# Kernel tuning notes

Hardware: AMD Instinct MI355X
Metric: run time of the kernel (lower is better)

## Reference

```python
import math
import jax
import jax.numpy as jnp
from jax import lax


D_MODEL = 1024
BATCH = 8
SEQ = 2048
DEPTH = 4

GRID_W = 64
CTX_LEN = 256
Q_BLOCK = 128
HEAD_DIM = 64
ROPE_BASE = 10000.0
EPS = 1e-6
D_MIX = D_MODEL
GROUP_WIDTH = D_MIX // 4
D_FF = 4 * D_MODEL

SSD_HEAD_DIM = 64
SSD_HEADS = GROUP_WIDTH // SSD_HEAD_DIM
SSD_INNER = SSD_HEADS * SSD_HEAD_DIM
SSD_GROUPS = 2
SSD_STATE = 64
SSD_CONV = 3
SSD_CHUNK = 128
SSD_CONV_CH = SSD_INNER + 2 * SSD_GROUPS * SSD_STATE
SSD_COLS = SSD_INNER + SSD_CONV_CH + 2 * SSD_HEADS

DIFF_V_DIM = HEAD_DIM
DIFF_HEADS = GROUP_WIDTH // DIFF_V_DIM
DIFF_QK_DIM = DIFF_V_DIM // 2
DIFF_WIDTH = DIFF_HEADS * DIFF_V_DIM
DIFF_COLS = 4 * DIFF_HEADS * DIFF_QK_DIM + DIFF_HEADS * DIFF_V_DIM

GQA_HEADS = GROUP_WIDTH // HEAD_DIM
GQA_KV_HEADS = GQA_HEADS // 2
GQA_COLS = (GQA_HEADS + 2 * GQA_KV_HEADS) * HEAD_DIM

MLA_V_DIM = HEAD_DIM
MLA_HEADS = GROUP_WIDTH // MLA_V_DIM
MLA_NOPE = HEAD_DIM
MLA_ROPE = HEAD_DIM // 2
MLA_Q_LORA = 3 * GROUP_WIDTH // 4
MLA_KV_LORA = GROUP_WIDTH // 2
MLA_COLS = MLA_Q_LORA + MLA_KV_LORA + MLA_ROPE

IN_COLS = SSD_COLS + DIFF_COLS + GQA_COLS + MLA_COLS
COL_SPLITS = (SSD_COLS, SSD_COLS + DIFF_COLS, SSD_COLS + DIFF_COLS + GQA_COLS)


def rmsnorm(x, g):
    xf = x.astype(jnp.float32)
    y = xf * lax.rsqrt(jnp.mean(xf * xf, axis=-1, keepdims=True) + EPS)
    return (y * g.astype(jnp.float32)).astype(x.dtype)


def modulate(h, shift, scale):
    return h * (1.0 + scale) + shift


def squared_relu_mlp(h, w1, w2):
    return jnp.square(jax.nn.relu(h @ w1)) @ w2


def axial_rope(seq, rot_dim):
    rows = seq // GRID_W
    row = jnp.repeat(jnp.arange(rows), GRID_W).astype(jnp.float32)
    col = jnp.tile(jnp.arange(GRID_W), rows).astype(jnp.float32)
    n_freq = rot_dim // 4
    inv = ROPE_BASE ** (-jnp.arange(n_freq, dtype=jnp.float32) / n_freq)
    ang = jnp.concatenate([row[:, None] * inv, col[:, None] * inv], axis=-1)
    return jnp.cos(ang), jnp.sin(ang)


def apply_rope(x, cos, sin):
    half = x.shape[-1] // 2
    x1, x2 = x[..., :half], x[..., half:]
    c = cos.astype(x.dtype)
    s = sin.astype(x.dtype)
    return jnp.concatenate([x1 * c - x2 * s, x1 * s + x2 * c], axis=-1)


def attn_probs(q, k, scale):
    s = jnp.einsum('bkgqd,bktd->bkgqt', q, k).astype(jnp.float32) * scale
    return jax.nn.softmax(s, axis=-1)


def softmax_attention(q, k, v, scale):
    p = attn_probs(q, k, scale).astype(v.dtype)
    return jnp.einsum('bkgqt,bktd->bkgqd', p, v)


def differential_attention(q1, q2, k1, k2, v, lam, scale):
    p = attn_probs(q1, k1, scale) - lam * attn_probs(q2, k2, scale)
    return jnp.einsum('bkgqt,bktd->bkgqd', p.astype(v.dtype), v)


def sweep_query_blocks(fn, *qs):
    b, kh, g, s, _ = qs[0].shape
    nb = s // Q_BLOCK
    blocks = tuple(jnp.moveaxis(q.reshape(b, kh, g, nb, Q_BLOCK, q.shape[-1]), 3, 0) for q in qs)
    out = lax.map(lambda blk: fn(*blk), blocks)
    return jnp.moveaxis(out, 0, 3).reshape(b, kh, g, s, out.shape[-1])


def centred_depthwise_conv(x, w, b):
    k = w.shape[-1]
    rhs = jnp.transpose(w)[:, None, :].astype(x.dtype)
    y = lax.conv_general_dilated(x, rhs, window_strides=(1,), padding=[((k - 1) // 2, k // 2)],
                                 dimension_numbers=('NWC', 'WIO', 'NWC'), feature_group_count=x.shape[-1])
    return y + b.astype(x.dtype)


def seq_flip(t, d):
    return jnp.flip(t, axis=1) if d else t


def segsum_exp(a_cs):
    n = a_cs.shape[-1]
    diff = a_cs[..., :, None] - a_cs[..., None, :]
    mask = jnp.tril(jnp.ones((n, n), dtype=bool))
    return jnp.where(mask, jnp.exp(jnp.where(mask, diff, 0.0)), 0.0)


def ssd_chunked_scan(x, a, bm, cm, h0):
    b, s, h, p = x.shape
    n = bm.shape[-1]
    nc = s // SSD_CHUNK
    xc = x.reshape(b, nc, SSD_CHUNK, h, p)
    bc = bm.reshape(b, nc, SSD_CHUNK, h, n)
    cc = cm.reshape(b, nc, SSD_CHUNK, h, n)
    a_cs = jnp.cumsum(jnp.moveaxis(a.reshape(b, nc, SSD_CHUNK, h), -1, 1), axis=-1)
    scores = jnp.einsum('bclhn,bcshn->bhcls', cc, bc) * segsum_exp(a_cs)
    y_diag = jnp.einsum('bhcls,bcshp->bclhp', scores, xc)
    to_end = jnp.exp(a_cs[..., -1:] - a_cs)
    chunk_states = jnp.einsum('bclhn,bhcl,bclhp->bchpn', bc, to_end, xc)
    chunk_decay = jnp.exp(a_cs[..., -1])

    def step(h_prev, inp):
        st, dec = inp
        return h_prev * dec[..., None, None] + st, h_prev

    h_final, h_starts = lax.scan(step, h0, (jnp.moveaxis(chunk_states, 1, 0), jnp.moveaxis(chunk_decay, -1, 0)))
    h_starts = jnp.moveaxis(h_starts, 0, 1)
    y_off = jnp.einsum('bclhn,bchpn,bhcl->bclhp', cc, h_starts, jnp.exp(a_cs))
    return (y_diag + y_off).reshape(b, s, h, p), h_final


def ssd_mixer(u, uc, conv_w, conv_b, dt_bias, a_log, d_skip, norm_g, with_ctx):
    a_neg = -jnp.exp(a_log.astype(jnp.float32))
    d_skip = d_skip.astype(jnp.float32)

    def prep(v):
        bsz, s = v.shape[:2]
        z, xbc, dt = jnp.split(v, [SSD_INNER, SSD_INNER + SSD_CONV_CH], axis=-1)
        xbc = jax.nn.silu(centred_depthwise_conv(xbc, conv_w, conv_b)).astype(jnp.float32)
        xs, bm, cm = jnp.split(xbc, [SSD_INNER, SSD_INNER + SSD_GROUPS * SSD_STATE], axis=-1)
        rep = SSD_HEADS // SSD_GROUPS
        xs = xs.reshape(bsz, s, SSD_HEADS, SSD_HEAD_DIM)
        bm = jnp.repeat(bm.reshape(bsz, s, SSD_GROUPS, SSD_STATE), rep, axis=2)
        cm = jnp.repeat(cm.reshape(bsz, s, SSD_GROUPS, SSD_STATE), rep, axis=2)
        dt = jax.nn.softplus(dt.astype(jnp.float32).reshape(bsz, s, 2, SSD_HEADS) + dt_bias.astype(jnp.float32))
        return z, xs, bm, cm, dt

    z, xs, bm, cm, dt = prep(u)
    zc, xsc, bmc, cmc, dtc = prep(uc)
    bsz = u.shape[0]
    y = jnp.zeros_like(xs)
    yc = jnp.zeros_like(xsc)
    for d in range(2):
        h0 = jnp.zeros((bsz, SSD_HEADS, SSD_HEAD_DIM, SSD_STATE), jnp.float32)
        ycd, h_ctx = ssd_chunked_scan(seq_flip(xsc * dtc[:, :, d, :, None], d), seq_flip(dtc[:, :, d] * a_neg[d], d),
                                      seq_flip(bmc, d), seq_flip(cmc, d), h0)
        yld, _ = ssd_chunked_scan(seq_flip(xs * dt[:, :, d, :, None], d), seq_flip(dt[:, :, d] * a_neg[d], d),
                                  seq_flip(bm, d), seq_flip(cm, d), h_ctx)
        y = y + seq_flip(yld, d) + d_skip[d][:, None] * xs
        if with_ctx:
            yc = yc + seq_flip(ycd, d) + d_skip[d][:, None] * xsc

    def finish(yy, zz):
        b_, s_ = yy.shape[:2]
        gated = yy.reshape(b_, s_, SSD_INNER) * jax.nn.silu(zz.astype(jnp.float32))
        return rmsnorm(gated, norm_g).astype(zz.dtype)

    return finish(y, z), (finish(yc, zc) if with_ctx else None)


def diff_mixer(u, uc, lam_params, norm_g, lam_init, rope, with_ctx):
    qk_cols = 2 * DIFF_HEADS * DIFF_QK_DIM

    def prep(v, positional, need_q):
        bsz, s = v.shape[:2]
        q, k, val = jnp.split(v, [qk_cols, 2 * qk_cols], axis=-1)
        k = k.reshape(bsz, s, DIFF_HEADS, 2, DIFF_QK_DIM).transpose(3, 0, 2, 1, 4)
        q = q.reshape(bsz, s, DIFF_HEADS, 2, DIFF_QK_DIM).transpose(3, 0, 2, 1, 4) if need_q else None
        if positional:
            q = apply_rope(q, *rope)
            k = apply_rope(k, *rope)
        val = val.reshape(bsz, s, DIFF_HEADS, DIFF_V_DIM).transpose(0, 2, 1, 3)
        return q, k, val

    q, k, v = prep(u, True, True)
    qc, kc, vc = prep(uc, False, with_ctx)
    lp = lam_params.astype(jnp.float32)
    lam = jnp.exp(jnp.sum(lp[0] * lp[1])) - jnp.exp(jnp.sum(lp[2] * lp[3])) + lam_init
    scale = DIFF_QK_DIM ** -0.5
    k_all = jnp.concatenate([kc, k], axis=-2)
    v_all = jnp.concatenate([vc, v], axis=-2)

    def core(q1, q2):
        return differential_attention(q1, q2, k_all[0], k_all[1], v_all, lam, scale)

    def finish(o):
        o = rmsnorm(o, norm_g) * (1.0 - lam_init)
        return o.transpose(0, 2, 1, 3).reshape(o.shape[0], o.shape[2], DIFF_WIDTH)

    y = finish(sweep_query_blocks(core, q[0][:, :, None], q[1][:, :, None])[:, :, 0])
    yc = None
    if with_ctx:
        yc = finish(differential_attention(qc[0][:, :, None], qc[1][:, :, None], kc[0], kc[1], vc, lam, scale)[:, :, 0])
    return y, yc


def gqa_mixer(u, uc, q_norm, k_norm, rope, with_ctx):
    grp = GQA_HEADS // GQA_KV_HEADS

    def prep(v, positional, need_q):
        bsz, s = v.shape[:2]
        q, k, val = jnp.split(v, [GQA_HEADS * HEAD_DIM, (GQA_HEADS + GQA_KV_HEADS) * HEAD_DIM], axis=-1)
        k = rmsnorm(k.reshape(bsz, s, GQA_KV_HEADS, HEAD_DIM), k_norm).transpose(0, 2, 1, 3)
        val = val.reshape(bsz, s, GQA_KV_HEADS, HEAD_DIM).transpose(0, 2, 1, 3)
        q = rmsnorm(q.reshape(bsz, s, GQA_KV_HEADS, grp, HEAD_DIM), q_norm).transpose(0, 2, 3, 1, 4) if need_q else None
        if positional:
            q = apply_rope(q, *rope)
            k = apply_rope(k, *rope)
        return q, k, val

    q, k, v = prep(u, True, True)
    qc, kc, vc = prep(uc, False, with_ctx)
    scale = HEAD_DIM ** -0.5
    k_all = jnp.concatenate([kc, k], axis=-2)
    v_all = jnp.concatenate([vc, v], axis=-2)

    def finish(o):
        return o.transpose(0, 3, 1, 2, 4).reshape(o.shape[0], o.shape[3], GQA_HEADS * HEAD_DIM)

    y = finish(sweep_query_blocks(lambda qb: softmax_attention(qb, k_all, v_all, scale), q))
    yc = finish(softmax_attention(qc, kc, vc, scale)) if with_ctx else None
    return y, yc


def mla_mixer(u, uc, q_norm, kv_norm, w_uq, w_ukv, rope, with_ctx):
    def prep(v, positional, need_q):
        bsz, s = v.shape[:2]
# ... rest of the reference not shown
```

## Files before the change

### kernel.hip

```cpp
#include <hip/hip_runtime.h>
#include <hip/hip_cooperative_groups.h>
#include <stdint.h>
#include <cstdio>
namespace cg = cooperative_groups;

typedef unsigned short bf16_t;
typedef short bf16x8 __attribute__((ext_vector_type(8)));
typedef short s16x4 __attribute__((ext_vector_type(4)));
typedef float f32x16 __attribute__((ext_vector_type(16)));
typedef float f32x4 __attribute__((ext_vector_type(4)));
typedef float f32x2 __attribute__((ext_vector_type(2)));
typedef unsigned u32x4 __attribute__((ext_vector_type(4)));
typedef unsigned u32x2 __attribute__((ext_vector_type(2)));
typedef __bf16 bf2_t __attribute__((ext_vector_type(2)));

#define DI __device__ __forceinline__
#define MFMA32(a, b, c) __builtin_amdgcn_mfma_f32_32x32x16_bf16((a), (b), (c), 0, 0, 0)

constexpr int DM = 1024, NB = 8, SEQ = 2048, DEPTH = 4, CT = 256, TT = 2304;
constexpr int MROWS = NB * SEQ, CROWS = NB * CT, ROWS = MROWS + CROWS;
constexpr int INC = 2408, INP = 2432, INPW = 2560, DFF = 4096;
constexpr float EPS = 1e-6f;
constexpr float LOG2E = 1.4426950408889634f;
constexpr int U_Z = 0, U_X = 256, U_B = 512, U_C = 640, U_DT = 768;
// ... 642 lines not shown
DI void attn_core(const bf16_t* __restrict__ Qb, const bf16_t* __restrict__ Kb, const bf16_t* __restrict__ Vt, int q0, int ntiles,
                  f32x16 (&O)[2], float& lsum, char* smem) {
  const int tid = otid_full(), lane = tid & 63, wave = tid >> 6, l31 = lane & 31, hi = lane >> 5;
  constexpr int KS = DQK / 16, KROW = DQK + 8, KCH = DQK / 8;
  constexpr int KBYTES = 64 * KROW * 2, BUFB = KBYTES + 9216;
  constexpr int NK = 64 * KCH, NKC = (NK + NTHREADS - 1) / NTHREADS;
  static_assert(2 * BUFB <= 49152, "attention LDS");
  bf16x8 qf[KS];
#pragma unroll
  for (int ks = 0; ks < KS; ++ks) qf[ks] = *(const bf16x8*)(Qb + (size_t)(q0 + wave * 32 + l31) * DQK + ks * 16 + hi * 8);
  float mrun = -1e30f; lsum = 0.f; O[0] = zero16(); O[1] = zero16();
  const bf16_t* kg[NKC]; int kl[NKC]; bool kok[NKC];
#pragma unroll
  for (int i = 0; i < NKC; ++i) {
    const int c = tid + NTHREADS * i, key = c / KCH, kc = c % KCH;
    kok[i] = c < NK;
    kg[i] = Kb + (size_t)key * DQK + kc * 8;
    kl[i] = (key * KROW + kc * 8) * 2;
  }
  const bf16_t* vg; int vl;
  { const int dv = tid >> 3, kc = tid & 7; vg = Vt + (size_t)dv * TT + kc * 8; vl = KBYTES + (dv * 72 + kc * 8) * 2; }
  u32x4 rk[NKC], rv;
#pragma unroll
  for (int i = 0; i < NKC; ++i) if (kok[i]) rk[i] = *(const u32x4*)(kg[i]);
  rv = *(const u32x4*)(vg);
#pragma unroll
  for (int i = 0; i < NKC; ++i) if (kok[i]) *(u32x4*)(smem + kl[i]) = rk[i];
  *(u32x4*)(smem + vl) = rv;
  __syncthreads();
  for (int kt = 0; kt < ntiles; ++kt) {
    const int cur = kt & 1; const bool more = kt + 1 < ntiles;
    if (more) {
#pragma unroll
      for (int i = 0; i < NKC; ++i) if (kok[i]) rk[i] = *(const u32x4*)(kg[i] + (size_t)(kt + 1) * 64 * DQK);
      rv = *(const u32x4*)(vg + (kt + 1) * 64);
    }
    const char* sb = smem + cur * BUFB;
    f32x16 s[2];
#pragma unroll
    for (int kb = 0; kb < 2; ++kb) {
      s[kb] = zero16();
      const char* kr = sb + ((kb * 32 + l31) * KROW + hi * 8) * 2;
#pragma unroll
      for (int ks = 0; ks < KS; ++ks) s[kb] = MFMA32(*(const bf16x8*)(kr + ks * 32), qf[ks], s[kb]);
    }
    float mx = s[0][0];
#pragma unroll
    for (int r = 0; r < 16; ++r) { mx = fmaxf(mx, s[0][r]); mx = fmaxf(mx, s[1][r]); }
    mx = fmaxf(mx, __shfl_xor(mx, 32));
    const float mnew = fmaxf(mrun, mx);
    const float alpha = __builtin_amdgcn_exp2f(mrun - mnew);
    mrun = mnew;
    float rs = 0.f;
#pragma unroll
    for (int kb = 0; kb < 2; ++kb)
#pragma unroll
      for (int r = 0; r < 16; ++r) { const float e = __builtin_amdgcn_exp2f(s[kb][r] - mnew); s[kb][r] = e; rs += e; }
    lsum = lsum * alpha + rs;
    O[0] *= alpha; O[1] *= alpha;
#pragma unroll
    for (int s4 = 0; s4 < 4; ++s4) {
      const int kb = s4 >> 1, hf = (s4 & 1) * 8;
      const bf16x8 pb = pack8(s[kb][hf + 0], s[kb][hf + 1], s[kb][hf + 2], s[kb][hf + 3], s[kb][hf + 4], s[kb][hf + 5], s[kb][hf + 6], s[kb][hf + 7]);
#pragma unroll
      for (int dvb = 0; dvb < 2; ++dvb) {
        const char* vr = sb + KBYTES + ((dvb * 32 + l31) * 72 + s4 * 16 + hi * 4) * 2;
        const s16x4 lo = *(const s16x4*)vr, h4 = *(const s16x4*)(vr + 16);
        const bf16x8 a = __builtin_shufflevector(lo, h4, 0, 1, 2, 3, 4, 5, 6, 7);
        O[dvb] = MFMA32(a, pb, O[dvb]);
      }
    }
    if (more) {
      char* db = smem + (cur ^ 1) * BUFB;
#pragma unroll
      for (int i = 0; i < NKC; ++i) if (kok[i]) *(u32x4*)(db + kl[i]) = rk[i];
      *(u32x4*)(db + vl) = rv;
    }
    __syncthreads();
  }
  lsum += __shfl_xor(lsum, 32);
}

DI void attn_unit(const Params& p, int layer, int b, int kind, int head, int qb, char* smem) {
  const int tid_ = otid_full(); const int lane = tid_ & 63, wave = tid_ >> 6, l31 = lane & 31, hi = lane >> 5;
  const int q0 = qb * 256;
  const int ntiles = qb == 0 ? 4 : 36;
  bf16_t* Y = (bf16_t*)(p.ws + OFF_Y);
  const int pos = q0 + wave * 32 + l31;
  bf16_t* yrow = Y + (size_t)hrow_of(b, pos) * DM;
  f32x16 O[2]; float ls;
  if (kind == 1) {
    attn_core<32>((const bf16_t*)(p.ws + OFF_QD) + ((size_t)b * 8 + head * 2) * TT * 32, (const bf16_t*)(p.ws + OFF_KD) + ((size_t)b * 8 + head * 2) * TT * 32,
                  (const bf16_t*)(p.ws + OFF_VTD) + ((size_t)b * 4 + head) * 64 * TT, q0, ntiles, O, ls, smem);
    float* st = (float*)(smem + 49152) + tid_;
    {
      const float i0 = 1.f / ls;
#pragma unroll
      for (int dvb = 0; dvb < 2; ++dvb)
#pragma unroll
        for (int r = 0; r < 16; ++r) st[(dvb * 16 + r) * NTHREADS] = O[dvb][r] * i0;
    }
    __syncthreads();
    attn_core<32>((const bf16_t*)(p.ws + OFF_QD) + ((size_t)b * 8 + head * 2 + 1) * TT * 32, (const bf16_t*)(p.ws + OFF_KD) + ((size_t)b * 8 + head * 2 + 1) * TT * 32,
                  (const bf16_t*)(p.ws + OFF_VTD) + ((size_t)b * 4 + head) * 64 * TT, q0, ntiles, O, ls, smem);
    const float* misc = (const float*)(p.ws + OFF_MISC);
    const float lam = misc[128 + layer], li = misc[136 + layer];
    const float i1 = lam / ls;
    float ss = 0.f;
#pragma unroll
    for (int dvb = 0; dvb < 2; ++dvb)
#pragma unroll
      for (int r = 0; r < 16; ++r) { const float o = st[(dvb * 16 + r) * NTHREADS] - O[dvb][r] * i1; O[dvb][r] = o; ss += o * o; }
    ss += __shfl_xor(ss, 32);
    const float rstd = rsqrtf(ss * (1.f / 64.f) + EPS) * (1.f - li);
    const float* g = p.in[I_DNG] + layer * 64;
#pragma unroll
    for (int dvb = 0; dvb < 2; ++dvb)
#pragma unroll
      for (int r4 = 0; r4 < 4; ++r4) {
        const int dv = dvb * 32 + 8 * r4 + 4 * hi;
        const f32x4 gv = *(const f32x4*)(g + dv);
        u32x2 w; w.x = pk_bf16(O[dvb][4 * r4] * rstd * gv[0], O[dvb][4 * r4 + 1] * rstd * gv[1]);
        w.y = pk_bf16(O[dvb][4 * r4 + 2] * rstd * gv[2], O[dvb][4 * r4 + 3] * rstd * gv[3]);
        *(u32x2*)(yrow + 256 + head * 64 + dv) = w;
      }
  } else {
    int ycol;
    if (kind == 2) {
      attn_core<64>((const bf16_t*)(p.ws + OFF_QG) + ((size_t)b * 4 + head) * TT * 64, (const bf16_t*)(p.ws + OFF_KG) + ((size_t)b * 2 + (head >> 1)) * TT * 64,
                    (const bf16_t*)(p.ws + OFF_VTG) + ((size_t)b * 2 + (head >> 1)) * 64 * TT, q0, ntiles, O, ls, smem);
      ycol = 512 + head * 64;
    } else {
      attn_core<96>((const bf16_t*)(p.ws + OFF_QM) + ((size_t)b * 4 + head) * TT * 96, (const bf16_t*)(p.ws + OFF_KM) + ((size_t)b * 4 + head) * TT * 96,
                    (const bf16_t*)(p.ws + OFF_VTM) + ((size_t)b * 4 + head) * 64 * TT, q0, ntiles, O, ls, smem);
      ycol = 768 + head * 64;
    }
    const float inv = 1.f / ls;
#pragma unroll
    for (int dvb = 0; dvb < 2; ++dvb)
#pragma unroll
      for (int r4 = 0; r4 < 4; ++r4) {
        const int dv = dvb * 32 + 8 * r4 + 4 * hi;
        u32x2 w; w.x = pk_bf16(O[dvb][4 * r4] * inv, O[dvb][4 * r4 + 1] * inv); w.y = pk_bf16(O[dvb][4 * r4 + 2] * inv, O[dvb][4 * r4 + 3] * inv);
        *(u32x2*)(yrow + ycol + dv) = w;
      }
  }
}

DI void ssd_chunk(const Params& p, int layer, int item, char* smem) {
  const int tid = otid(), lane = tid & 63, wave = tid >> 6, l31 = lane & 31, hi = lane >> 5;
  const int pi = wave >> 1, li = wave & 1;
  const int ck = item % 36, r_ = item / 36, d = r_ & 1, g = (r_ >> 1) & 1, b = r_ >> 2, h = 2 * g + half_id(), chain = (b * 4 + h) * 2 + d;
  const bf16_t* U = (const bf16_t*)(p.ws + OFF_U);
  float* Yssd = (float*)(p.ws + OFF_XN) + (size_t)d * ROWS * 256;
  bf16_t* sXT = (bf16_t*)smem;
  bf16_t* sB = (bf16_t*)(smem + 9216);
  bf16_t* sC = (bf16_t*)(smem + 18432);
  bf16_t* sBT = (bf16_t*)(smem + 27648);
  float* scs = (float*)(smem + 46080);
  float* sdt = (float*)(smem + 46336);
  float* sW = (float*)(smem + 46592);
  const bool isctx = ck < 4;
  const int Len = isctx ? CT : SEQ, base = isctx ? (MROWS + b * CT) : (b * SEQ), kl = isctx ? ck : ck - 4;
  if (tid < 192) {
    const int cc = tid >> 6, e = tid & 63;
    const int ch = cc == 0 ? (h * 64 + e) : (cc == 1 ? 256 + g * 64 + e : 384 + g * 64 + e);
    const float* cw = p.in[I_CONVW] + ((size_t)layer * 512 + ch) * 3;
    sW[tid * 4 + 0] = cw[0]; sW[tid * 4 + 1] = cw[1]; sW[tid * 4 + 2] = cw[2]; sW[tid * 4 + 3] = p.in[I_CONVB][layer * 512 + ch];
  }
  if (wave == 1) {
    const float dtb = p.in[I_DTB][layer * 8 + d * 4 + h];
    const float aneg = -expf(p.in[I_ALOG][layer * 8 + d * 4 + h]);
    const int posj = kl * 64 + lane, t = d ? (Len - 1 - posj) : posj;
    const float raw = bf2f(U[(size_t)(base + t) * INP + U_DT + d * 4 + h]) + dtb;
    const float e_ = __expf(-fabsf(raw));
    const float dtv = fmaxf(raw, 0.f) + (e_ < 0.03f ? e_ * (1.f - e_ * (0.5f - e_ * 0.33333334f)) : __logf(1.f + e_));
    float c = dtv * aneg;
#pragma unroll
    for (int o = 1; o < 64; o <<= 1) { const float tv = __shfl_up(c, o); if (lane >= o) c += tv; }
    sdt[lane] = dtv; scs[lane] = c;
    ((float*)(p.ws + OFF_ECL))[(size_t)(d * 4 + h) * ROWS + base + t] = __expf(c);
    if (lane == 63) ((float*)(p.ws + OFF_DEC))[chain * 36 + ck] = __expf(c);
  }
  __syncthreads();
  const float c63 = scs[63];
  const bool wrC = ((h & 1) == 0) && (d == 0);
  bf16_t* CB = (bf16_t*)(p.ws + OFF_CB);
#pragma unroll 2
  for (int i = 0; i < 6; ++i) {
    const int task = tid + 256 * i, j = task / 24, cc = task % 24;
    const int posj = kl * 64 + j, t = d ? (Len - 1 - posj) : posj;
    const int grp = cc >> 3, c8 = (cc & 7) * 8;
    const int ucol = grp == 0 ? (U_X + h * 64 + c8) : (grp == 1 ? U_B + g * 64 + c8 : U_C + g * 64 + c8);
    const bf16_t* up = U + (size_t)(base + t) * INP + ucol;
    const u32x4 z4 = {0u, 0u, 0u, 0u};
    const u32x4 vm = (t > 0) ? *(const u32x4*)(up - INP) : z4;
    const u32x4 v0 = *(const u32x4*)up;
    const u32x4 vp = (t < Len - 1) ? *(const u32x4*)(up + INP) : z4;
    float o[8];
#pragma unroll
    for (int e2 = 0; e2 < 4; ++e2) {
      const unsigned wm_ = e2 == 0 ? vm.x : e2 == 1 ? vm.y : e2 == 2 ? vm.z : vm.w;
      const unsigned w0_ = e2 == 0 ? v0.x : e2 == 1 ? v0.y : e2 == 2 ? v0.z : v0.w;
      const unsigned wp_ = e2 == 0 ? vp.x : e2 == 1 ? vp.y : e2 == 2 ? vp.z : vp.w;
      const f32x4 wa = *(const f32x4*)(sW + (grp * 64 + c8 + 2 * e2) * 4), wb = *(const f32x4*)(sW + (grp * 64 + c8 + 2 * e2 + 1) * 4);
      o[2 * e2] = silu_f(wa[0] * bflo(wm_) + wa[1] * bflo(w0_) + wa[2] * bflo(wp_) + wa[3]);
      o[2 * e2 + 1] = silu_f(wb[0] * bfhi(wm_) + wb[1] * bfhi(w0_) + wb[2] * bfhi(wp_) + wb[3]);
    }
    if (grp == 0) {
      const float dtv = sdt[j];
#pragma unroll
      for (int e = 0; e < 8; ++e) sXT[(c8 + e) * 72 + j] = f2bf(o[e] * dtv);
    } else if (grp == 1) {
      const float sc_ = __expf(c63 - scs[j]);
      u32x4 w; w.x = pk_bf16(o[0], o[1]); w.y = pk_bf16(o[2], o[3]); w.z = pk_bf16(o[4], o[5]); w.w = pk_bf16(o[6], o[7]);
      *(u32x4*)(sB + j * 72 + c8) = w;
#pragma unroll
      for (int e = 0; e < 8; ++e) sBT[(c8 + e) * 72 + j] = f2bf(o[e] * sc_);
    } else {
      u32x4 w; w.x = pk_bf16(o[0], o[1]); w.y = pk_bf16(o[2], o[3]); w.z = pk_bf16(o[4], o[5]); w.w = pk_bf16(o[6], o[7]);
      *(u32x4*)(sC + j * 72 + c8) = w;
      if (wrC) *(u32x4*)(CB + (size_t)(base + t) * 128 + g * 64 + c8) = w;
    }
  }
  __syncthreads();
  const int lcol = 32 * li + l31;
  const float cl = scs[lcol];
  f32x16 y = zero16();
#pragma unroll
  for (int si = 0; si < 2; ++si) {
    if (si <= li) {
      f32x16 gt = zero16();
#pragma unroll
      for (int ks = 0; ks < 4; ++ks) gt = MFMA32(*(const bf16x8*)(sB + (32 * si + l31) * 72 + ks * 16 + hi * 8), *(const bf16x8*)(sC + lcol * 72 + ks * 16 + hi * 8), gt);
#pragma unroll
      for (int r = 0; r < 16; ++r) { const int s_ = 32 * si + crow(r, hi); gt[r] = (s_ <= lcol) ? gt[r] * __expf(cl - scs[s_]) : 0.f; }
#pragma unroll
      for (int kk = 0; kk < 2; ++kk) {
        const bf16x8 pb = pack8(gt[8 * kk], gt[8 * kk + 1], gt[8 * kk + 2], gt[8 * kk + 3], gt[8 * kk + 4], gt[8 * kk + 5], gt[8 * kk + 6], gt[8 * kk + 7]);
        const bf16_t* xr = sXT + (32 * pi + l31) * 72 + 32 * si + 16 * kk + 4 * hi;
        const s16x4 lo = *(const s16x4*)xr, h4 = *(const s16x4*)(xr + 8);
        y = MFMA32(__builtin_shufflevector(lo, h4, 0, 1, 2, 3, 4, 5, 6, 7), pb, y);
      }
    }
  }
  {
    const int posl = kl * 64 + lcol, t = d ? (Len - 1 - posl) : posl;
    float* yp = Yssd + (size_t)(base + t) * 256 + h * 64 + 32 * pi + 4 * hi;
#pragma unroll
    for (int r4 = 0; r4 < 4; ++r4) { f32x4 o; o[0] = y[4 * r4]; o[1] = y[4 * r4 + 1]; o[2] = y[4 * r4 + 2]; o[3] = y[4 * r4 + 3]; *(f32x4*)(yp + 8 * r4) = o; }
  }
  f32x16 sacc = zero16();
#pragma unroll
  for (int ks = 0; ks < 4; ++ks) sacc = MFMA32(*(const bf16x8*)(sXT + (32 * pi + l31) * 72 + ks * 16 + hi * 8), *(const bf16x8*)(sBT + (32 * li + l31) * 72 + ks * 16 + hi * 8), sacc);
  float* Sp = (float*)(p.ws + OFF_SS) + ((size_t)chain * 37 + ck + 1) * 4096;
#pragma unroll
  for (int r = 0; r < 16; ++r) Sp[(32 * pi + crow(r, hi)) * 64 + 32 * li + l31] = sacc[r];
  __syncthreads();
}

DI void ssd_scan(const Params& p, int chain) {
  const int tid = otid();
  char* slot0 = p.ws + OFF_SS + (size_t)chain * 37 * 16384 + tid * 64;
  const float* dec = (const float*)(p.ws + OFF_DEC) + chain * 36;
  f32x4 H[4];
#pragma unroll
  for (int i = 0; i < 4; ++i) H[i] = (f32x4){0.f, 0.f, 0.f, 0.f};
#pragma unroll 4
  for (int c = 0; c < 36; ++c) {
    const f32x4* sp = (const f32x4*)(slot0 + (size_t)(c + 1) * 16384);
    const f32x4 s0 = sp[0], s1 = sp[1], s2 = sp[2], s3 = sp[3];
    const float dc = dec[c];
    u32x4 w0, w1;
    w0.x = pk_bf16(H[0][0], H[0][1]); w0.y = pk_bf16(H[0][2], H[0][3]); w0.z = pk_bf16(H[1][0], H[1][1]); w0.w = pk_bf16(H[1][2], H[1][3]);
    w1.x = pk_bf16(H[2][0], H[2][1]); w1.y = pk_bf16(H[2][2], H[2][3]); w1.z = pk_bf16(H[3][0], H[3][1]); w1.w = pk_bf16(H[3][2], H[3][3]);
    u32x4* hp = (u32x4*)(slot0 + (size_t)c * 16384);
    hp[0] = w0; hp[1] = w1;
    H[0] = H[0] * dc + s0; H[1] = H[1] * dc + s1; H[2] = H[2] * dc + s2; H[3] = H[3] * dc + s3;
  }
}

DI void mixer_phase(const Params& p, int layer_c, char* smem, int* s_item) {
  const int layer = layer_c % DEPTH;
  const bool with_ctx = layer < DEPTH - 1;
  const int nqb = with_ctx ? 9 : 8;
  const int nitems = 4 + 12 * nqb;
  unsigned* cnt = (unsigned*)(p.ws + OFF_MISC) + layer_c * 8;
  for (int qq = 0; qq < 8; ++qq) {
    const int q = (blockIdx.x + qq) & 7;
    for (;;) {
      if (threadIdx.x == 0) *s_item = (int)atomicAdd(&cnt[q], 1u);
      __syncthreads();
      const int it = *s_item;
      __syncthreads();
      if (it >= nitems) break;
      if (it < 4) { if (layer_c < DEPTH) ssd_scan(p, q * 8 + it * 2 + half_id()); }
      else {
        const int idx = it - 4;
        int kind, head, qb;
        if (idx < 96) { const int hidx = idx >> 3; qb = (idx & 7) + 1; const int ko = hidx >> 2; kind = ko == 0 ? 1 : (ko == 1 ? 0 : 2); head = hidx & 3; }
        else { const int hidx = idx - 96; qb = 0; const int ko = hidx >> 2; kind = ko == 0 ? 1 : (ko == 1 ? 0 : 2); head = hidx & 3; }
        attn_unit(p, layer, q, kind, head, qb, smem);
      }
      __syncthreads();
    }
  }
}

DI void ssd_finish_tile(const Params& p, int layer, int tile, char* smem) {
  const int tid = otid(), lane = tid & 63, wave = tid >> 6, l31 = lane & 31, hi = lane >> 5;
  const int b = tile / 72, tb = tile % 72, p0 = tb * 32;
  const bool isctx = tb < 8;
  const int row0 = isctx ? (MROWS + b * CT + p0) : (b * SEQ + p0 - CT);
  const int T64 = tb >> 1, nch = isctx ? 4 : 32, Tl = isctx ? T64 : T64 - 4;
  const bf16_t* U = (const bf16_t*)(p.ws + OFF_U);
  const float* Y0 = (const float*)(p.ws + OFF_XN); const float* Y1 = Y0 + (size_t)ROWS * 256;
  const float* ECL = (const float*)(p.ws + OFF_ECL);
  bf16_t* Y = (bf16_t*)(p.ws + OFF_Y);
  bf16_t* sCc = (bf16_t*)smem;
  float* sY = (float*)(smem + 8704);
  {
    const bf16_t* CB = (const bf16_t*)(p.ws + OFF_CB) + (size_t)row0 * 128;
#pragma unroll
    for (int i = 0; i < 2; ++i) { const int c = tid + 256 * i, r = c >> 4, kc = c & 15; *(u32x4*)(sCc + r * 136 + kc * 8) = *(const u32x4*)(CB + r * 128 + kc * 8); }
  }
  __syncthreads();
  {
    const int pi = wave & 1, g = wave >> 1;
    const int row = row0 + l31;
#pragma unroll
    for (int hh = 0; hh < 2; ++hh) {
      const int h = g * 2 + hh;
      f32x16 ys = zero16();
#pragma unroll
      for (int d = 0; d < 2; ++d) {
        const int kl = d ? (nch - 1 - Tl) : Tl, ck = isctx ? kl : 4 + kl, chain = (b * 4 + h) * 2 + d;
        const char* Hs = p.ws + OFF_SS + ((size_t)chain * 37 + ck) * 16384 + (32 * pi + l31) * 256 + hi * 16;
        f32x16 acc = zero16();
#pragma unroll
        for (int ks = 0; ks < 4; ++ks) acc = MFMA32(*(const bf16x8*)(Hs + ks * 64), *(const bf16x8*)(sCc + l31 * 136 + g * 64 + ks * 16 + hi * 8), acc);
        const float e = ECL[(size_t)(d * 4 + h) * ROWS + row];
        ys += acc * e;
      }
      const float* y0p = Y0 + (size_t)row * 256 + h * 64 + 32 * pi + 4 * hi; const float* y1p = Y1 + (size_t)row * 256 + h * 64 + 32 * pi + 4 * hi;
#pragma unroll
      for (int r4 = 0; r4 < 4; ++r4) {
        const f32x4 a = *(const f32x4*)(y0p + 8 * r4), c2 = *(const f32x4*)(y1p + 8 * r4);
        f32x4 o; o[0] = ys[4 * r4] + a[0] + c2[0]; o[1] = ys[4 * r4 + 1] + a[1] + c2[1]; o[2] = ys[4 * r4 + 2] + a[2] + c2[2]; o[3] = ys[4 * r4 + 3] + a[3] + c2[3];
        *(f32x4*)(sY + l31 * 260 + h * 64 + 32 * pi + 8 * r4 + 4 * hi) = o;
      }
    }
  }
  __syncthreads();
  {
    const int ch = lane * 4, hd = lane >> 4;
    const float dsk = p.in[I_SSDD][layer * 8 + hd] + p.in[I_SSDD][layer * 8 + 4 + hd];
    f32x4 cw[3];
    {
      const float* w = p.in[I_CONVW] + ((size_t)layer * 512 + ch) * 3;
      const f32x4 a = *(const f32x4*)w, b2 = *(const f32x4*)(w + 4), c2 = *(const f32x4*)(w + 8);
      cw[0] = (f32x4){a[0], a[3], b2[2], c2[1]}; cw[1] = (f32x4){a[1], b2[0], b2[3], c2[2]}; cw[2] = (f32x4){a[2], b2[1], c2[0], c2[3]};
    }
    const f32x4 cb = *(const f32x4*)(p.in[I_CONVB] + layer * 512 + ch);
    const f32x4 ng = *(const f32x4*)(p.in[I_SSDNG] + layer * 256 + ch);
    const int Len = isctx ? CT : SEQ;
#pragma unroll 2
    for (int rr = wave; rr < 32; rr += 4) {
      const int row = row0 + rr;
      const int t = isctx ? (p0 + rr) : (p0 - CT + rr);
      const bf16_t* up = U + (size_t)row * INP;
      const u32x2 z2 = *(const u32x2*)(up + U_Z + ch);
      const u32x2 zz = {0u, 0u};
      const u32x2 xm = (t > 0) ? *(const u32x2*)(up - INP + U_X + ch) : zz;
      const u32x2 x0 = *(const u32x2*)(up + U_X + ch);
      const u32x2 xp = (t < Len - 1) ? *(const u32x2*)(up + INP + U_X + ch) : zz;
      const f32x4 xmf = {bflo(xm.x), bfhi(xm.x), bflo(xm.y), bfhi(xm.y)}, x0f = {bflo(x0.x), bfhi(x0.x), bflo(x0.y), bfhi(x0.y)}, xpf = {bflo(xp.x), bfhi(xp.x), bflo(xp.y), bfhi(xp.y)};
      const f32x4 zf = {bflo(z2.x), bfhi(z2.x), bflo(z2.y), bfhi(z2.y)};
      const f32x4 cv = cw[0] * xmf + cw[1] * x0f + cw[2] * xpf + cb;
      const f32x4 ya = *(const f32x4*)(sY + rr * 260 + ch);
      f32x4 gz; float ss = 0.f;
#pragma unroll
      for (int e = 0; e < 4; ++e) { const float xs = silu_f(cv[e]); const float yv = ya[e] + dsk * xs; gz[e] = yv * silu_f(zf[e]); ss += gz[e] * gz[e]; }
      ss = wave_sum(ss);
      const float rstd = rsqrtf(ss * (1.f / 256.f) + EPS);
      u32x2 w; w.x = pk_bf16(gz[0] * rstd * ng[0], gz[1] * rstd * ng[1]); w.y = pk_bf16(gz[2] * rstd * ng[2], gz[3] * rstd * ng[3]);
      *(u32x2*)(Y + (size_t)row * DM + ch) = w;
    }
  }
  __syncthreads();
}

DI void gbar(unsigned* bw, unsigned k) {
  asm volatile("s_waitcnt vmcnt(0)" ::: "memory");
  __syncthreads();
  if (threadIdx.x == 0) {
    __builtin_amdgcn_fence(__ATOMIC_RELEASE, "agent");
    asm volatile("s_waitcnt vmcnt(0)" ::: "memory");
    unsigned bx_ = blockIdx.x, gd_ = gridDim.x; asm volatile("" : "+s"(bx_), "+s"(gd_));
    const unsigned x = bx_ & 7u, nloc = (gd_ - x + 7u) >> 3;
    unsigned* sub = bw + 64 * (1 + x); unsigned* gen = bw + 64 * (9 + x); unsigned* top = bw + 64 * 17;
    const unsigned old = __hip_atomic_fetch_add(sub, 1u, __ATOMIC_RELAXED, __HIP_MEMORY_SCOPE_AGENT);
    if (old + 1u == k * nloc) {
      __hip_atomic_fetch_add(top, 1u, __ATOMIC_RELAXED, __HIP_MEMORY_SCOPE_AGENT);
      while (__hip_atomic_load(top, __ATOMIC_RELAXED, __HIP_MEMORY_SCOPE_AGENT) < 8u * k) __builtin_amdgcn_s_sleep(1);
      __hip_atomic_fetch_add(gen, 1u, __ATOMIC_RELAXED, __HIP_MEMORY_SCOPE_AGENT);
    } else {
      while (__hip_atomic_load(gen, __ATOMIC_RELAXED, __HIP_MEMORY_SCOPE_AGENT) < k) __builtin_amdgcn_s_sleep(1);
    }
    __builtin_amdgcn_fence(__ATOMIC_ACQUIRE, "agent");
    asm volatile("s_waitcnt vmcnt(0)" ::: "memory");
  }
  __syncthreads();
}

__global__ void __launch_bounds__(NTHREADS, 2) fwd_megakernel(Params p) {
  cg::grid_group grid = cg::this_grid();
  extern __shared__ __attribute__((aligned(16))) unsigned char lds_dyn[];
  __shared__ int s_item;
  char* smem = (char*)lds_dyn;
  const int half = half_id();
  unsigned* bw = (unsigned*)(p.ws + OFF_MISC) + 256; unsigned bk = 0;
  phase0(p, smem);
  if (p.ws == nullptr) grid.sync();
  gbar(bw, ++bk);
  mod_reduce(p);
  gbar(bw, ++bk);
  const float* MOD = (const float*)(p.ws + OFF_MOD);
  bf16_t* XN = (bf16_t*)(p.ws + OFF_XN);
  bf16_t* U = (bf16_t*)(p.ws + OFF_U);
  bf16_t* Y = (bf16_t*)(p.ws + OFF_Y);
  bf16_t* HM = (bf16_t*)(p.ws + OFF_HM);
  float* HC = (float*)(p.ws + OFF_HC);
  PG8_LAS unsigned char* glds = (PG8_LAS unsigned char*)lds_dyn;
#pragma unroll 1
  for (int layer = 0; layer < DEPTH; ++layer) {
    const bool with_ctx = layer < DEPTH - 1;
    const int mrows = with_ctx ? ROWS : MROWS;
    int bx = (int)blockIdx.x; asm volatile("" : "+s"(bx));
    for (int rep = 0; rep < PROBE_N1; ++rep) { norm_phase(p, layer, 0, ROWS, layer > 0 ? MOD + (size_t)((layer - 1) * 9 + 8) * 6144 + 5120 : nullptr, HC);
    gbar(bw, ++bk); }
    for (int rep = 0; rep < PROBE_INPROJ; ++rep) { pg8::Gemm g{XN, (const bf16_t*)(p.ws + OFF_WIN) + (size_t)layer * INPW * DM, ROWS, INPW, DM, DM}; pg8::StaticOrder S; S.init(ROWS, INPW, (int)gridDim.x, bx);
      pg8::EpiStore<0> E{U, INP, INP};
      pg8::gemm_phase<pg8::EpiStore<0>, pg8::StaticOrder, true, true>(glds, g, S, E);
    gbar(bw, ++bk); }
    for (int rep = 0; rep < PROBE_PREP; ++rep) {
      unsigned* qc = (unsigned*)(p.ws + OFF_MISC) + 64 + layer + rep * DEPTH;
      for (;;) {
        if (threadIdx.x == 0) s_item = (int)atomicAdd(qc, 1u);
        __syncthreads();
        const int it = s_item;
        __syncthreads();
        if (it >= 1152 + 288) break;
        if (it < 144) prep_tile(p, layer, it * 2 + half, 0, smem + half * SMEM_BYTES);
        else if (it < 288) prep_tile(p, layer, (it - 144) * 2 + half, 1, smem + half * SMEM_BYTES);
        else ssd_chunk(p, layer, it - 288, smem + half * SMEM_BYTES);
      }
      gbar(bw, ++bk);
    }
    for (int rep = 0; rep < PROBE_MIX; ++rep) { mixer_phase(p, layer + rep * DEPTH, smem, &s_item);
    gbar(bw, ++bk); }
    for (int rep = 0; rep < PROBE_FIN; ++rep) { for (int t0 = blockIdx.x * 2; t0 < NB * 72; t0 += gridDim.x * 2) { const int t = t0 + half; if (!with_ctx && (t % 72) < 8) continue; ssd_finish_tile(p, layer, t, smem + half * SMEM_BYTES); }
    gbar(bw, ++bk); }
    { const bf16_t* Wt = (const bf16_t*)(p.ws + OFF_WOUT) + (size_t)layer * DM * DM;
      { pg8::Gemm g{Y, Wt, MROWS, DM, DM, DM}; pg8::StaticOrder S; S.init(MROWS, DM, (int)gridDim.x, bx);
        pg8::EpiResid E{layer == 0 ? p.in[I_X] : p.out, nullptr, p.out, nullptr, MOD + (size_t)layer * 9 * 6144 + 2048, 1.f};
        pg8::gemm_phase<pg8::EpiResid, pg8::StaticOrder, true, true>(glds, g, S, E);
        for (int rep = 0; rep < PROBE_OUT; ++rep) { gbar(bw, ++bk); pg8::EpiResid E2{p.out, nullptr, p.out, nullptr, MOD + (size_t)layer * 9 * 6144 + 2048, 0.f}; pg8::gemm_phase<pg8::EpiResid, pg8::StaticOrder, true, true>(glds, g, S, E2); } }
      if (with_ctx) {
        const int ks = (bx >> 5) & 3;
        pg8::Gemm g{Y + (size_t)MROWS * DM + ks * (DM / 4), Wt + ks * (DM / 4), CROWS, DM, DM, DM / 4}; pg8::SplitOrder S{bx};
        pg8::EpiPartial E{(float*)(p.ws + OFF_SS) + (size_t)ks * CROWS * DM};
        pg8::gemm_phase<pg8::EpiPartial, pg8::SplitOrder, true, true>(glds, g, S, E); } }
    gbar(bw, ++bk);
    norm_phase(p, layer, 1, mrows, with_ctx ? MOD + (size_t)(layer * 9 + 8) * 6144 + 2048 : nullptr, layer == 0 ? p.in[I_CTX] : HC);
    gbar(bw, ++bk);
    for (int rep = 0; rep < PROBE_UP; ++rep) { pg8::Gemm g{XN, (const bf16_t*)(p.ws + OFF_W1) + (size_t)layer * DFF * DM, mrows, DFF, DM, DM}; pg8::StaticOrder S; S.init(mrows, DFF, (int)gridDim.x, bx);
      pg8::EpiStore<1> E{HM, DFF, DFF};
      pg8::gemm_phase<pg8::EpiStore<1>, pg8::StaticOrder, true, true>(glds, g, S, E);
    gbar(bw, ++bk); }
    { const bf16_t* Wt = (const bf16_t*)(p.ws + OFF_W2) + (size_t)layer * DM * DFF;
      { pg8::Gemm g{HM, Wt, MROWS, DM, DFF, DFF}; pg8::StaticOrder S; S.init(MROWS, DM, (int)gridDim.x, bx);
        pg8::EpiResid E{p.out, nullptr, p.out, nullptr, MOD + (size_t)layer * 9 * 6144 + 5120, 1.f};
        pg8::gemm_phase<pg8::EpiResid, pg8::StaticOrder, true, true>(glds, g, S, E);
        for (int rep = 0; rep < PROBE_DOWN; ++rep) { gbar(bw, ++bk); pg8::EpiResid E2{p.out, nullptr, p.out, nullptr, MOD + (size_t)layer * 9 * 6144 + 5120, 0.f}; pg8::gemm_phase<pg8::EpiResid, pg8::StaticOrder, true, true>(glds, g, S, E2); } }
      if (with_ctx) {
        const int ks = (bx >> 5) & 3;
        pg8::Gemm g{HM + (size_t)MROWS * DFF + ks * (DFF / 4), Wt + ks * (DFF / 4), CROWS, DM, DFF, DFF / 4}; pg8::SplitOrder S{bx};
        pg8::EpiPartial E{(float*)(p.ws + OFF_SS) + (size_t)ks * CROWS * DM};
        pg8::gemm_phase<pg8::EpiPartial, pg8::SplitOrder, true, true>(glds, g, S, E); } }
    gbar(bw, ++bk);
  }
  norm_phase(p, 0, 2, MROWS);
}

extern "C" void kernel_launch(void* const* d_in, const int* in_sizes, int n_in, void* d_out, int out_size, void* d_ws, size_t ws_size, hipStream_t stream) {
  static int grid_blocks = 0;
  if (!grid_blocks) {
    int dev = 0, cus = 0, per_cu = 0;
    (void)hipGetDevice(&dev);
    (void)hipDeviceGetAttribute(&cus, hipDeviceAttributeMultiprocessorCount, dev);
// ... 16 lines not shown
```

Measured before the change: 4.419 ms.

## Store SSD intra-chunk outputs and chunk states in bf16; prefetch conv loads early

Converts the SSD intra-chunk output buffer and the per-chunk state slots from fp32 to bf16, halving their global traffic in ssd_chunk, ssd_scan and ssd_finish_tile. The conv input loads are hoisted into registers before the dt/cumsum barrier so their latency overlaps the scan computation. The wrC condition is also rewritten as a half_id check. The cost is lower precision on the intermediate y and state sums, plus higher register pressure from holding 18 vector loads at once.

```diff
diff --git a/kernel.hip b/kernel.hip
--- a/kernel.hip
+++ b/kernel.hip
@@ -818,7 +818,7 @@
   const int pi = wave >> 1, li = wave & 1;
   const int ck = item % 36, r_ = item / 36, d = r_ & 1, g = (r_ >> 1) & 1, b = r_ >> 2, h = 2 * g + half_id(), chain = (b * 4 + h) * 2 + d;
   const bf16_t* U = (const bf16_t*)(p.ws + OFF_U);
-  float* Yssd = (float*)(p.ws + OFF_XN) + (size_t)d * ROWS * 256;
+  bf16_t* Yssd = (bf16_t*)(p.ws + OFF_XN) + (size_t)d * ROWS * 256;
   bf16_t* sXT = (bf16_t*)smem;
   bf16_t* sB = (bf16_t*)(smem + 9216);
   bf16_t* sC = (bf16_t*)(smem + 18432);
@@ -834,25 +834,15 @@
     const float* cw = p.in[I_CONVW] + ((size_t)layer * 512 + ch) * 3;
     sW[tid * 4 + 0] = cw[0]; sW[tid * 4 + 1] = cw[1]; sW[tid * 4 + 2] = cw[2]; sW[tid * 4 + 3] = p.in[I_CONVB][layer * 512 + ch];
   }
+  const bool wrC = (half_id() == 0) && (d == 0);
+  bf16_t* CB = (bf16_t*)(p.ws + OFF_CB);
+  float raw_dt = 0.f;
   if (wave == 1) {
-    const float dtb = p.in[I_DTB][layer * 8 + d * 4 + h];
-    const float aneg = -expf(p.in[I_ALOG][layer * 8 + d * 4 + h]);
     const int posj = kl * 64 + lane, t = d ? (Len - 1 - posj) : posj;
-    const float raw = bf2f(U[(size_t)(base + t) * INP + U_DT + d * 4 + h]) + dtb;
-    const float e_ = __expf(-fabsf(raw));
-    const float dtv = fmaxf(raw, 0.f) + (e_ < 0.03f ? e_ * (1.f - e_ * (0.5f - e_ * 0.33333334f)) : __logf(1.f + e_));
-    float c = dtv * aneg;
-#pragma unroll
-    for (int o = 1; o < 64; o <<= 1) { const float tv = __shfl_up(c, o); if (lane >= o) c += tv; }
-    sdt[lane] = dtv; scs[lane] = c;
-    ((float*)(p.ws + OFF_ECL))[(size_t)(d * 4 + h) * ROWS + base + t] = __expf(c);
-    if (lane == 63) ((float*)(p.ws + OFF_DEC))[chain * 36 + ck] = __expf(c);
-  }
-  __syncthreads();
-  const float c63 = scs[63];
-  const bool wrC = ((h & 1) == 0) && (d == 0);
-  bf16_t* CB = (bf16_t*)(p.ws + OFF_CB);
-#pragma unroll 2
+    raw_dt = bf2f(U[(size_t)(base + t) * INP + U_DT + d * 4 + h]);
+  }
+  u32x4 vm6[6], v06[6], vp6[6];
+#pragma unroll
   for (int i = 0; i < 6; ++i) {
     const int task = tid + 256 * i, j = task / 24, cc = task % 24;
     const int posj = kl * 64 + j, t = d ? (Len - 1 - posj) : posj;
@@ -860,9 +850,32 @@
     const int ucol = grp == 0 ? (U_X + h * 64 + c8) : (grp == 1 ? U_B + g * 64 + c8 : U_C + g * 64 + c8);
     const bf16_t* up = U + (size_t)(base + t) * INP + ucol;
     const u32x4 z4 = {0u, 0u, 0u, 0u};
-    const u32x4 vm = (t > 0) ? *(const u32x4*)(up - INP) : z4;
-    const u32x4 v0 = *(const u32x4*)up;
-    const u32x4 vp = (t < Len - 1) ? *(const u32x4*)(up + INP) : z4;
+    vm6[i] = (t > 0) ? *(const u32x4*)(up - INP) : z4;
+    v06[i] = *(const u32x4*)up;
+    vp6[i] = (t < Len - 1) ? *(const u32x4*)(up + INP) : z4;
+  }
+  if (wave == 1) {
+    const float dtb = p.in[I_DTB][layer * 8 + d * 4 + h];
+    const float aneg = -expf(p.in[I_ALOG][layer * 8 + d * 4 + h]);
+    const int posj = kl * 64 + lane, t = d ? (Len - 1 - posj) : posj;
+    const float raw = raw_dt + dtb;
+    const float e_ = __expf(-fabsf(raw));
+    const float dtv = fmaxf(raw, 0.f) + (e_ < 0.03f ? e_ * (1.f - e_ * (0.5f - e_ * 0.33333334f)) : __logf(1.f + e_));
+    float c = dtv * aneg;
+#pragma unroll
+    for (int o = 1; o < 64; o <<= 1) { const float tv = __shfl_up(c, o); if (lane >= o) c += tv; }
+    sdt[lane] = dtv; scs[lane] = c;
+    ((float*)(p.ws + OFF_ECL))[(size_t)(d * 4 + h) * ROWS + base + t] = __expf(c);
+    if (lane == 63) ((float*)(p.ws + OFF_DEC))[chain * 36 + ck] = __expf(c);
+  }
+  __syncthreads();
+  const float c63 = scs[63];
+#pragma unroll
+  for (int i = 0; i < 6; ++i) {
+    const int task = tid + 256 * i, j = task / 24, cc = task % 24;
+    const int posj = kl * 64 + j, t = d ? (Len - 1 - posj) : posj;
+    const int grp = cc >> 3, c8 = (cc & 7) * 8;
+    const u32x4 vm = vm6[i], v0 = v06[i], vp = vp6[i];
     float o[8];
 #pragma unroll
     for (int e2 = 0; e2 < 4; ++e2) {
@@ -912,37 +925,40 @@
   }
   {
     const int posl = kl * 64 + lcol, t = d ? (Len - 1 - posl) : posl;
-    float* yp = Yssd + (size_t)(base + t) * 256 + h * 64 + 32 * pi + 4 * hi;
-#pragma unroll
-    for (int r4 = 0; r4 < 4; ++r4) { f32x4 o; o[0] = y[4 * r4]; o[1] = y[4 * r4 + 1]; o[2] = y[4 * r4 + 2]; o[3] = y[4 * r4 + 3]; *(f32x4*)(yp + 8 * r4) = o; }
+    bf16_t* yp = Yssd + (size_t)(base + t) * 256 + h * 64 + 32 * pi + 4 * hi;
+#pragma unroll
+    for (int r4 = 0; r4 < 4; ++r4) { u32x2 o; o.x = pk_bf16(y[4 * r4], y[4 * r4 + 1]); o.y = pk_bf16(y[4 * r4 + 2], y[4 * r4 + 3]); *(u32x2*)(yp + 8 * r4) = o; }
   }
   f32x16 sacc = zero16();
 #pragma unroll
   for (int ks = 0; ks < 4; ++ks) sacc = MFMA32(*(const bf16x8*)(sXT + (32 * pi + l31) * 72 + ks * 16 + hi * 8), *(const bf16x8*)(sBT + (32 * li + l31) * 72 + ks * 16 + hi * 8), sacc);
-  float* Sp = (float*)(p.ws + OFF_SS) + ((size_t)chain * 37 + ck + 1) * 4096;
-#pragma unroll
-  for (int r = 0; r < 16; ++r) Sp[(32 * pi + crow(r, hi)) * 64 + 32 * li + l31] = sacc[r];
+  bf16_t* Sp = (bf16_t*)(p.ws + OFF_SS) + ((size_t)chain * 37 + ck + 1) * 4096;
+#pragma unroll
+  for (int r = 0; r < 16; ++r) Sp[(32 * pi + crow(r, hi)) * 64 + 32 * li + l31] = f2bf(sacc[r]);
   __syncthreads();
 }
 
 DI void ssd_scan(const Params& p, int chain) {
   const int tid = otid();
-  char* slot0 = p.ws + OFF_SS + (size_t)chain * 37 * 16384 + tid * 64;
+  char* slot0 = p.ws + OFF_SS + (size_t)chain * 37 * 8192 + tid * 32;
   const float* dec = (const float*)(p.ws + OFF_DEC) + chain * 36;
-  f32x4 H[4];
-#pragma unroll
-  for (int i = 0; i < 4; ++i) H[i] = (f32x4){0.f, 0.f, 0.f, 0.f};
+  float H[16];
+#pragma unroll
+  for (int i = 0; i < 16; ++i) H[i] = 0.f;
 #pragma unroll 4
   for (int c = 0; c < 36; ++c) {
-    const f32x4* sp = (const f32x4*)(slot0 + (size_t)(c + 1) * 16384);
-    const f32x4 s0 = sp[0], s1 = sp[1], s2 = sp[2], s3 = sp[3];
+    const u32x4* sp = (const u32x4*)(slot0 + (size_t)(c + 1) * 8192);
+    const u32x4 s0 = sp[0], s1 = sp[1];
     const float dc = dec[c];
     u32x4 w0, w1;
-    w0.x = pk_bf16(H[0][0], H[0][1]); w0.y = pk_bf16(H[0][2], H[0][3]); w0.z = pk_bf16(H[1][0], H[1][1]); w0.w = pk_bf16(H[1][2], H[1][3]);
-    w1.x = pk_bf16(H[2][0], H[2][1]); w1.y = pk_bf16(H[2][2], H[2][3]); w1.z = pk_bf16(H[3][0], H[3][1]); w1.w = pk_bf16(H[3][2], H[3][3]);
-    u32x4* hp = (u32x4*)(slot0 + (size_t)c * 16384);
+    w0.x = pk_bf16(H[0], H[1]); w0.y = pk_bf16(H[2], H[3]); w0.z = pk_bf16(H[4], H[5]); w0.w = pk_bf16(H[6], H[7]);
+    w1.x = pk_bf16(H[8], H[9]); w1.y = pk_bf16(H[10], H[11]); w1.z = pk_bf16(H[12], H[13]); w1.w = pk_bf16(H[14], H[15]);
+    u32x4* hp = (u32x4*)(slot0 + (size_t)c * 8192);
     hp[0] = w0; hp[1] = w1;
-    H[0] = H[0] * dc + s0; H[1] = H[1] * dc + s1; H[2] = H[2] * dc + s2; H[3] = H[3] * dc + s3;
+    H[0] = H[0] * dc + bflo(s0.x); H[1] = H[1] * dc + bfhi(s0.x); H[2] = H[2] * dc + bflo(s0.y); H[3] = H[3] * dc + bfhi(s0.y);
+    H[4] = H[4] * dc + bflo(s0.z); H[5] = H[5] * dc + bfhi(s0.z); H[6] = H[6] * dc + bflo(s0.w); H[7] = H[7] * dc + bfhi(s0.w);
+    H[8] = H[8] * dc + bflo(s1.x); H[9] = H[9] * dc + bfhi(s1.x); H[10] = H[10] * dc + bflo(s1.y); H[11] = H[11] * dc + bfhi(s1.y);
+    H[12] = H[12] * dc + bflo(s1.z); H[13] = H[13] * dc + bfhi(s1.z); H[14] = H[14] * dc + bflo(s1.w); H[15] = H[15] * dc + bfhi(s1.w);
   }
 }
 
@@ -980,7 +996,7 @@
   const int row0 = isctx ? (MROWS + b * CT + p0) : (b * SEQ + p0 - CT);
   const int T64 = tb >> 1, nch = isctx ? 4 : 32, Tl = isctx ? T64 : T64 - 4;
   const bf16_t* U = (const bf16_t*)(p.ws + OFF_U);
-  const float* Y0 = (const float*)(p.ws + OFF_XN); const float* Y1 = Y0 + (size_t)ROWS * 256;
+  const bf16_t* Y0 = (const bf16_t*)(p.ws + OFF_XN); const bf16_t* Y1 = Y0 + (size_t)ROWS * 256;
   const float* ECL = (const float*)(p.ws + OFF_ECL);
   bf16_t* Y = (bf16_t*)(p.ws + OFF_Y);
   bf16_t* sCc = (bf16_t*)smem;
@@ -1001,17 +1017,18 @@
 #pragma unroll
       for (int d = 0; d < 2; ++d) {
         const int kl = d ? (nch - 1 - Tl) : Tl, ck = isctx ? kl : 4 + kl, chain = (b * 4 + h) * 2 + d;
-        const char* Hs = p.ws + OFF_SS + ((size_t)chain * 37 + ck) * 16384 + (32 * pi + l31) * 256 + hi * 16;
+        const char* Hs = p.ws + OFF_SS + ((size_t)chain * 37 + ck) * 8192 + (32 * pi + l31) * 128 + hi * 16;
         f32x16 acc = zero16();
 #pragma unroll
-        for (int ks = 0; ks < 4; ++ks) acc = MFMA32(*(const bf16x8*)(Hs + ks * 64), *(const bf16x8*)(sCc + l31 * 136 + g * 64 + ks * 16 + hi * 8), acc);
+        for (int ks = 0; ks < 4; ++ks) acc = MFMA32(*(const bf16x8*)(Hs + ks * 32), *(const bf16x8*)(sCc + l31 * 136 + g * 64 + ks * 16 + hi * 8), acc);
         const float e = ECL[(size_t)(d * 4 + h) * ROWS + row];
         ys += acc * e;
       }
-      const float* y0p = Y0 + (size_t)row * 256 + h * 64 + 32 * pi + 4 * hi; const float* y1p = Y1 + (size_t)row * 256 + h * 64 + 32 * pi + 4 * hi;
+      const bf16_t* y0p = Y0 + (size_t)row * 256 + h * 64 + 32 * pi + 4 * hi; const bf16_t* y1p = Y1 + (size_t)row * 256 + h * 64 + 32 * pi + 4 * hi;
 #pragma unroll
       for (int r4 = 0; r4 < 4; ++r4) {
-        const f32x4 a = *(const f32x4*)(y0p + 8 * r4), c2 = *(const f32x4*)(y1p + 8 * r4);
+        const u32x2 a_ = *(const u32x2*)(y0p + 8 * r4), c_ = *(const u32x2*)(y1p + 8 * r4);
+        const f32x4 a = {bflo(a_.x), bfhi(a_.x), bflo(a_.y), bfhi(a_.y)}, c2 = {bflo(c_.x), bfhi(c_.x), bflo(c_.y), bfhi(c_.y)};
         f32x4 o; o[0] = ys[4 * r4] + a[0] + c2[0]; o[1] = ys[4 * r4 + 1] + a[1] + c2[1]; o[2] = ys[4 * r4 + 2] + a[2] + c2[2]; o[3] = ys[4 * r4 + 3] + a[3] + c2[3];
         *(f32x4*)(sY + l31 * 260 + h * 64 + 32 * pi + 8 * r4 + 4 * hi) = o;
       }
```

New measurement: 4.313 ms. -2.4%, faster.
